# Performance work log

Measured on AMD Instinct MI355X. Metric: run time of the kernel, lower is better.

The kernel has to match this reference:

```python
"""Hybrid decoder layer: parallel head groups (short gated conv | gated linear attention) + causal ConvFFN,
with sandwich RMSNorm and adaLN conditioning on a per-sequence vector c.

Inputs:  x (BATCH, SEQ, D_MODEL) float32, c (BATCH, D_MODEL) float32, per-layer weights (leading DEPTH axis).
Output:  (BATCH, SEQ, D_MODEL).
"""
import jax, jax.numpy as jnp
from jax import lax
import numpy as np

D_MODEL = 2048
BATCH = 2
SEQ = 16384
DEPTH = 1

D_MIX = D_MODEL
CONV_W = D_MIX // 2
GLA_HEADS = 4
GLA_DV = D_MIX - CONV_W
HEAD_V = GLA_DV // GLA_HEADS
GLA_DK = GLA_DV // 2
HEAD_K = GLA_DK // GLA_HEADS
GATE_RANK = 16
GATE_TAU = 16
CHUNK = 64
CONV_K = 3
D_FF = 5632
EPS = 1e-6
D_IN = 3 * CONV_W + 2 * GLA_DK + 2 * GLA_DV + GATE_RANK


def rmsnorm(x, w):
    x32 = x.astype(jnp.float32)
    y = x32 * lax.rsqrt(jnp.mean(x32 * x32, axis=-1, keepdims=True) + EPS)
    return (y * w.astype(jnp.float32)).astype(x.dtype)


def causal_dwconv3(u, w):
    s = u.shape[1]
    up = jnp.pad(u, ((0, 0), (CONV_K - 1, 0), (0, 0)))
    return up[:, :s] * w[0] + up[:, 1:s + 1] * w[1] + up[:, 2:] * w[2]


def gla_chunked(q, k, v, log_a):
    bsz, s, h, dk = q.shape
    dv = v.shape[-1]
    nc = s // CHUNK

    def to_chunks(t):
        return t.reshape(bsz, nc, CHUNK, h, t.shape[-1]).transpose(1, 0, 3, 2, 4).astype(jnp.float32)

    mask = jnp.tril(jnp.ones((CHUNK, CHUNK), dtype=bool))[None, None, :, :, None]

    def step(state, inp):
        qc, kc, vc, gc = inp
        b = jnp.cumsum(gc, axis=2)
        diff = b[:, :, :, None, :] - b[:, :, None, :, :]
        decay = jnp.exp(jnp.where(mask, diff, -jnp.inf))
        scores = jnp.einsum('bhid,bhjd,bhijd->bhij', qc, kc, decay)
        o = jnp.einsum('bhij,bhje->bhie', scores, vc) + jnp.einsum('bhid,bhde->bhie', qc * jnp.exp(b), state)
        b_last = b[:, :, -1:, :]
        state = jnp.exp(b_last[:, :, 0, :])[..., None] * state + jnp.einsum(
            'bhjd,bhje->bhde', kc * jnp.exp(b_last - b), vc)
        return state, o

    state0 = jnp.zeros((bsz, h, dk, dv), jnp.float32)
    _, o = lax.scan(step, state0, (to_chunks(q), to_chunks(k), to_chunks(v), to_chunks(log_a)))
    return o.transpose(1, 0, 3, 2, 4).reshape(bsz, s, h, dv)


def hybrid_mixer(h, w_in, conv_w, gate_w2, gate_b, gla_norm_w, w_out):
    bsz, s, _ = h.shape
    proj = h @ w_in
    splits = np.cumsum([CONV_W, CONV_W, CONV_W, GLA_DK, GLA_DK, GLA_DV, GLA_DV])
    cb, cc, cx, q, k, v, r, a_lr = jnp.split(proj, splits, axis=-1)
    y_conv = cb * causal_dwconv3(cc * cx, conv_w)
    log_a = jax.nn.log_sigmoid((a_lr @ gate_w2 + gate_b).astype(jnp.float32)) / GATE_TAU
    q = q.reshape(bsz, s, GLA_HEADS, HEAD_K) * (HEAD_K ** -0.5)
    k = k.reshape(bsz, s, GLA_HEADS, HEAD_K)
    v = v.reshape(bsz, s, GLA_HEADS, HEAD_V)
    log_a = log_a.reshape(bsz, s, GLA_HEADS, HEAD_K)
    o = gla_chunked(q, k, v, log_a).astype(h.dtype)
    o = rmsnorm(o, gla_norm_w) * jax.nn.silu(r.reshape(bsz, s, GLA_HEADS, HEAD_V))
    y_gla = o.reshape(bsz, s, GLA_DV)
    return jnp.concatenate([y_conv, y_gla], axis=-1) @ w_out


def conv_ffn(h, w_up, ffn_conv_w, w_down):
    u = causal_dwconv3(h @ w_up, ffn_conv_w)
    g, val = jnp.split(u, 2, axis=-1)
    return (jax.nn.silu(g) * val) @ w_down


def setup_inputs(seed: int = 0) -> dict:
    key = jax.random.key(seed)
    ks = jax.random.split(key, 20)
    n = jax.random.normal
    f = jnp.float32
    L = DEPTH
    return {
        "x": n(ks[0], (BATCH, SEQ, D_MODEL), f),
        "c": n(ks[1], (BATCH, D_MODEL), f),
        "w_mod": n(ks[2], (L, D_MODEL, 6 * D_MODEL), f) * (0.5 * D_MODEL ** -0.5),
        "b_mod": 0.01 * n(ks[3], (L, 6 * D_MODEL), f),
        "mix_pre_w": 1.0 + 0.05 * n(ks[4], (L, D_MODEL), f),
        "mix_post_w": 1.0 + 0.05 * n(ks[5], (L, D_MODEL), f),
        "w_in": n(ks[6], (L, D_MODEL, D_IN), f) * D_MODEL ** -0.5,
        "conv_w": n(ks[7], (L, CONV_K, CONV_W), f) * CONV_K ** -0.5,
        "gate_w2": n(ks[8], (L, GATE_RANK, GLA_DK), f) * GATE_RANK ** -0.5,
        "gate_b": 0.01 * n(ks[9], (L, GLA_DK), f),
        "gla_norm_w": 1.0 + 0.05 * n(ks[10], (L, HEAD_V), f),
        "w_out": n(ks[11], (L, D_MIX, D_MODEL), f) * D_MIX ** -0.5,
        "ffn_pre_w": 1.0 + 0.05 * n(ks[12], (L, D_MODEL), f),
        "ffn_post_w": 1.0 + 0.05 * n(ks[13], (L, D_MODEL), f),
        "w_up": n(ks[14], (L, D_MODEL, 2 * D_FF), f) * D_MODEL ** -0.5,
        "ffn_conv_w": n(ks[15], (L, CONV_K, 2 * D_FF), f) * CONV_K ** -0.5,
        "w_down": n(ks[16], (L, D_FF, D_MODEL), f) * D_FF ** -0.5,
    }


def reference(x, c, w_mod, b_mod, mix_pre_w, mix_post_w, w_in, conv_w, gate_w2, gate_b, gla_norm_w,
              w_out, ffn_pre_w, ffn_post_w, w_up, ffn_conv_w, w_down):
    c_act = jax.nn.silu(c)
    for l in range(DEPTH):
        mod = (c_act @ w_mod[l] + b_mod[l])[:, None, :]
        sh_m, sc_m, g_m, sh_f, sc_f, g_f = jnp.split(mod, 6, axis=-1)
        h = rmsnorm(x, mix_pre_w[l]) * (1 + sc_m) + sh_m
        y = hybrid_mixer(h, w_in[l], conv_w[l], gate_w2[l], gate_b[l], gla_norm_w[l], w_out[l])
        x = x + g_m * rmsnorm(y, mix_post_w[l])
        h = rmsnorm(x, ffn_pre_w[l]) * (1 + sc_f) + sh_f
        y = conv_ffn(h, w_up[l], ffn_conv_w[l], w_down[l])
        x = x + g_f * rmsnorm(y, ffn_post_w[l])
    return x
```

## Files before the change

kernel.hip:

```cpp
#include <hip/hip_runtime.h>
#include <hip/hip_cooperative_groups.h>
#include <cstdio>
#include <cstdint>
namespace cg = cooperative_groups;
namespace pg8 {
#define PG8_LAS __attribute__((address_space(3)))
typedef unsigned short bf16_t;
typedef short bf16x8 __attribute__((ext_vector_type(8)));
typedef float f32x4 __attribute__((ext_vector_type(4)));
typedef unsigned u32x4 __attribute__((ext_vector_type(4)));
typedef unsigned u32x2 __attribute__((ext_vector_type(2)));
typedef float f32x2 __attribute__((ext_vector_type(2)));
constexpr int BM = 256, BK = 64, HALF = 128, HTB = HALF * BK * 2  , STAGE_BYTES = 8 * HTB, NXCD = 8, WGM = 8;

__host__ __device__ __forceinline__ int lds_byte(int r, int c) { const int st = (r >> 4) * 2 + (c >> 5), rr = r & 15, cc = c & 31, ob = rr * 64 + cc * 2; return st * 1024 + (ob ^ (((ob >> 9) & 1) << 5)); }
__host__ __device__ __forceinline__ void stage_rc(int b, int& R, int& C) { const int st = b / 1024, sb = b % 1024, swz = sb ^ (((sb >> 9) & 1) << 5); R = (st >> 1) * 16 + swz / 64; C = (st & 1) * 32 + (swz % 64) / 2; }
__host__ __device__ __forceinline__ int perm32(int rho) { const int n = rho >> 4, i = rho & 15; return 8 * (i >> 2) + 4 * n + (i & 3); }

struct Unit { int pm, pn; };
struct Gemm { const bf16_t* A; const bf16_t* Bt; int M, N, K; };

struct StaticOrder {
    int nM, nN, nwg, G, c;
    __host__ __device__ void init(int M, int N, int G_, int c_) { nM = M / BM; nN = N / BM; nwg = nM * nN; G = G_; c = c_; }
// ... 384 lines not shown
    for (int r = 0; r < 16; ++r) g.w2r[r] = a.in[I_GW2][r * 512 + h * 128 + d];
    g.gb = a.in[I_GB][h * 128 + d];
}
__device__ __forceinline__ void gates_compute(const GateIn& g, LAS float* aL, LAS float* tot, int tid, float (&bq)[16], float& blast) {
    if (tid < 256) *(LAS f32x4*)(aL + 4 * tid) = g.av;
    const int d = tid & 127, ig = tid >> 7;
    __syncthreads();
    float run = 0.f;
#pragma unroll
    for (int ii = 0; ii < 16; ++ii) { const LAS f32x4* ar = (const LAS f32x4*)(aL + (16 * ig + ii) * 16); float z = g.gb;
#pragma unroll
        for (int r4 = 0; r4 < 4; ++r4) { const f32x4 av = ar[r4]; z += av.x * g.w2r[4 * r4] + av.y * g.w2r[4 * r4 + 1] + av.z * g.w2r[4 * r4 + 2] + av.w * g.w2r[4 * r4 + 3]; }
        const float ls = fminf(z, 0.f) - __logf(1.0f + __expf(-fabsf(z)));
        run += ls * (1.0f / 16.0f); bq[ii] = run; }
    tot[ig * 128 + d] = run;
    __syncthreads();
    float off = 0.f, all = 0.f;
#pragma unroll
    for (int gg = 0; gg < 4; ++gg) { const float t = tot[gg * 128 + d]; all += t; off += (gg < ig) ? t : 0.f; }
#pragma unroll
    for (int ii = 0; ii < 16; ++ii) bq[ii] += off;
    blast = all;
}

__device__ __forceinline__ void phase_g1(const Args& a, LAS unsigned char* lds, int tid, int lane, int wave) {
    LAS float* aL = (LAS float*)lds; LAS float* tot = (LAS float*)(lds + 4096); LAS bf16* kdT = (LAS bf16*)(lds + 8192);
    LAS bf16* Kr = (LAS bf16*)(lds + 26624); LAS bf16* Vs = (LAS bf16*)(lds + 44032);
    const bf16* proj = (const bf16*)(a.ws + WS_PROJ); bf16* S = (bf16*)(a.ws + WS_S); float* dec = (float*)(a.ws + WS_DEC);
    const int d = tid & 127, ig = tid >> 7, r16 = lane & 15, q4 = lane >> 4;
    for (int unit = blockIdx.x; unit < 2048; unit += gridDim.x) {
        const int bh = unit >> 8, n = unit & 255, b = bh >> 2, h = bh & 3, m0 = b * SEQ + n * 64;
        float bq[16], blast;
        GateIn gin; gates_load(a, m0, h, tid, gin);
        v4u kreg[2], vreg[4];
#pragma unroll
        for (int s2 = 0; s2 < 2; ++s2) { const int c = tid + 512 * s2; kreg[s2] = *(const v4u*)(proj + (size_t)(m0 + (c >> 4)) * NIN + C_K + h * 128 + 8 * (c & 15)); }
#pragma unroll
        for (int s4 = 0; s4 < 4; ++s4) { const int c = tid + 512 * s4; vreg[s4] = *(const v4u*)(proj + (size_t)(m0 + (c >> 5)) * NIN + C_V + h * 256 + 8 * (c & 31)); }
        gates_compute(gin, aL, tot, tid, bq, blast);
#pragma unroll
        for (int s2 = 0; s2 < 2; ++s2) { const int c = tid + 512 * s2; *(LAS v4u*)(Kr + (c >> 4) * 136 + 8 * (c & 15)) = kreg[s2]; }
#pragma unroll
        for (int s4 = 0; s4 < 4; ++s4) { const int c = tid + 512 * s4; *(LAS v4u*)(Vs + (c >> 5) * 264 + 8 * (c & 31)) = vreg[s4]; }
        __syncthreads();
        { float kd[16];
#pragma unroll
          for (int ii = 0; ii < 16; ++ii) kd[ii] = bf1(Kr[(16 * ig + ii) * 136 + d]) * __expf(blast - bq[ii]);
          v4u w0, w1; w0.x = pk2(kd[0], kd[1]); w0.y = pk2(kd[2], kd[3]); w0.z = pk2(kd[4], kd[5]); w0.w = pk2(kd[6], kd[7]);
          w1.x = pk2(kd[8], kd[9]); w1.y = pk2(kd[10], kd[11]); w1.z = pk2(kd[12], kd[13]); w1.w = pk2(kd[14], kd[15]);
          *(LAS v4u*)(kdT + d * 72 + 16 * ig) = w0; *(LAS v4u*)(kdT + d * 72 + 16 * ig + 8) = w1;
          if (ig == 0) dec[unit * 128 + d] = __expf(blast); }
        bf16x8 vf[2][2];
#pragma unroll
        for (int nt = 0; nt < 2; ++nt)
#pragma unroll
            for (int ks = 0; ks < 2; ++ks)
#pragma unroll
                for (int jj = 0; jj < 8; ++jj) vf[nt][ks][jj] = (short)Vs[(32 * ks + 8 * q4 + jj) * 264 + 32 * wave + 16 * nt + r16];
        __syncthreads();
        f32x4 acc[8][2];
#pragma unroll
        for (int mt = 0; mt < 8; ++mt)
#pragma unroll
            for (int nt = 0; nt < 2; ++nt) acc[mt][nt] = (f32x4){0.f, 0.f, 0.f, 0.f};
#pragma unroll
        for (int mt = 0; mt < 8; ++mt)
#pragma unroll
            for (int ks = 0; ks < 2; ++ks) { const bf16x8 af = *(const LAS bf16x8*)(kdT + (16 * mt + r16) * 72 + 32 * ks + 8 * q4);
#pragma unroll
                for (int nt = 0; nt < 2; ++nt) acc[mt][nt] = __builtin_amdgcn_mfma_f32_16x16x32_bf16(af, vf[nt][ks], acc[mt][nt], 0, 0, 0); }
        bf16* Su = S + (size_t)unit * 32768;
#pragma unroll
        for (int mt = 0; mt < 8; ++mt)
#pragma unroll
            for (int nt = 0; nt < 2; ++nt) { v2u w; w.x = pk2(acc[mt][nt][0], acc[mt][nt][1]); w.y = pk2(acc[mt][nt][2], acc[mt][nt][3]);
                *(v2u*)(Su + (32 * wave + 16 * nt + r16) * 128 + 16 * mt + 4 * q4) = w; }
        __syncthreads();
    }
    bf16* Y = (bf16*)(a.ws + WS_H);
    for (int item = blockIdx.x; item < M / 64; item += gridDim.x) {
        const int c0 = 8 * (tid & 127), mr = item * 64 + 16 * (tid >> 7);
        float w0[8], w1[8], w2[8], p1[8], p2[8];
#pragma unroll
        for (int e = 0; e < 8; ++e) { w0[e] = a.in[I_CONVW][c0 + e]; w1[e] = a.in[I_CONVW][1024 + c0 + e]; w2[e] = a.in[I_CONVW][2048 + c0 + e]; p1[e] = 0.f; p2[e] = 0.f; }
        if ((mr & (SEQ - 1)) != 0) {
            float c1[8], x1[8]; const bf16* r2 = proj + (size_t)(mr - 2) * NIN + c0; const bf16* r1 = proj + (size_t)(mr - 1) * NIN + c0;
            unpack8(*(const v4u*)(r2 + C_CC), c1); unpack8(*(const v4u*)(r2 + C_CX), x1);
#pragma unroll
            for (int e = 0; e < 8; ++e) p2[e] = c1[e] * x1[e];
            unpack8(*(const v4u*)(r1 + C_CC), c1); unpack8(*(const v4u*)(r1 + C_CX), x1);
#pragma unroll
            for (int e = 0; e < 8; ++e) p1[e] = c1[e] * x1[e];
        }
        for (int r0 = 0; r0 < 16; r0 += 4) {
            v4u rb[4], rc[4], rx[4];
#pragma unroll
            for (int q = 0; q < 4; ++q) { const bf16* rp = proj + (size_t)(mr + r0 + q) * NIN + c0; rb[q] = *(const v4u*)(rp + C_CB); rc[q] = *(const v4u*)(rp + C_CC); rx[q] = *(const v4u*)(rp + C_CX); }
#pragma unroll
            for (int q = 0; q < 4; ++q) { float cb[8], cc[8], cx[8], o[8];
                unpack8(rb[q], cb); unpack8(rc[q], cc); unpack8(rx[q], cx);
#pragma unroll
                for (int e = 0; e < 8; ++e) { const float p0 = cc[e] * cx[e]; o[e] = cb[e] * (w0[e] * p2[e] + w1[e] * p1[e] + w2[e] * p0); p2[e] = p1[e]; p1[e] = p0; }
                *(v4u*)(Y + (size_t)(mr + r0 + q) * D + c0) = pack8(o); }
        }
    }
}

__device__ __forceinline__ void phase_g2(const Args& a, int tid) {
    unsigned* S = (unsigned*)(a.ws + WS_S); const float* dec = (const float*)(a.ws + WS_DEC);
    const int total = gridDim.x * NT;
    for (int idx = blockIdx.x * NT + tid; idx < 8 * 16384; idx += total) {
        const int bh = idx >> 14, r = idx & 16383, d0 = (2 * r) & 127;
        float s0 = 0.f, s1 = 0.f;
        for (int n0 = 0; n0 < 256; n0 += 16) {
            unsigned w[16]; f32x2 dd[16];
#pragma unroll
            for (int i = 0; i < 16; ++i) { const int unit = bh * 256 + n0 + i; w[i] = S[(size_t)unit * 16384 + r]; dd[i] = *(const f32x2*)(dec + unit * 128 + d0); }
#pragma unroll
            for (int i = 0; i < 16; ++i) { const int unit = bh * 256 + n0 + i; S[(size_t)unit * 16384 + r] = pk2(s0, s1);
                s0 = dd[i].x * s0 + bflo(w[i]); s1 = dd[i].y * s1 + bfhi(w[i]); }
        }
    }
}

__device__ __forceinline__ void phase_g3(const Args& a, LAS unsigned char* lds, int tid, int lane, int wave) {
    LAS float* aL = (LAS float*)lds; LAS float* tot = (LAS float*)(lds + 4096); LAS float* part = (LAS float*)(lds + 6144); LAS float* rstdL = (LAS float*)(lds + 8192);
    LAS bf16* Qs = (LAS bf16*)(lds + 8704); LAS bf16* Ks = (LAS bf16*)(lds + 8704 + 17408); LAS bf16* Ps = (LAS bf16*)(lds + 8704 + 2 * 17408);
    LAS bf16* Vs = (LAS bf16*)(lds + 52736); LAS bf16* Rs = (LAS bf16*)(lds + 86528);
    const bf16* proj = (const bf16*)(a.ws + WS_PROJ); const bf16* S = (const bf16*)(a.ws + WS_S); bf16* Y = (bf16*)(a.ws + WS_H);
    const int d = tid & 127, ig = tid >> 7, r16 = lane & 15, q4 = lane >> 4;
    for (int unit = blockIdx.x; unit < 2048; unit += gridDim.x) {
        const int bh = unit >> 8, n = unit & 255, b = bh >> 2, h = bh & 3, m0 = b * SEQ + n * 64;
        float bq[16], blast;
        GateIn gin; gates_load(a, m0, h, tid, gin);
        v4u qreg[2], kreg[2], vreg[4], rreg[4];
#pragma unroll
        for (int s2 = 0; s2 < 2; ++s2) { const int c = tid + 512 * s2; const bf16* rp = proj + (size_t)(m0 + (c >> 4)) * NIN + h * 128 + 8 * (c & 15); qreg[s2] = *(const v4u*)(rp + C_Q); kreg[s2] = *(const v4u*)(rp + C_K); }
#pragma unroll
        for (int s4 = 0; s4 < 4; ++s4) { const int c = tid + 512 * s4; const bf16* rp = proj + (size_t)(m0 + (c >> 5)) * NIN + h * 256 + 8 * (c & 31); vreg[s4] = *(const v4u*)(rp + C_V); rreg[s4] = *(const v4u*)(rp + C_R); }
        const bf16* Su = S + (size_t)unit * 32768;
        bf16x8 sf[4][2];
#pragma unroll
        for (int ks = 0; ks < 4; ++ks)
#pragma unroll
            for (int nt = 0; nt < 2; ++nt) sf[ks][nt] = *(const bf16x8*)(Su + (32 * wave + 16 * nt + r16) * 128 + 32 * ks + 8 * q4);
        gates_compute(gin, aL, tot, tid, bq, blast);
#pragma unroll
        for (int s2 = 0; s2 < 2; ++s2) { const int c = tid + 512 * s2; *(LAS v4u*)(Qs + (c >> 4) * 136 + 8 * (c & 15)) = qreg[s2]; *(LAS v4u*)(Ks + (c >> 4) * 136 + 8 * (c & 15)) = kreg[s2]; }
#pragma unroll
        for (int s4 = 0; s4 < 4; ++s4) { const int c = tid + 512 * s4; *(LAS v4u*)(Vs + (c >> 5) * 264 + 8 * (c & 31)) = vreg[s4]; *(LAS v4u*)(Rs + (c >> 5) * 264 + 8 * (c & 31)) = rreg[s4]; }
        __syncthreads();
#pragma unroll
        for (int ii = 0; ii < 16; ++ii) { const int i = 16 * ig + ii;
            const float qv = bf1(Qs[i * 136 + d]), kv = bf1(Ks[i * 136 + d]);
            Qs[i * 136 + d] = (bf16)(pk2(qv * 0.08838834764831845f * __expf(bq[ii]), 0.f) & 0xffffu);
            Ks[i * 136 + d] = (bf16)(pk2(kv * __expf(-bq[ii]), 0.f) & 0xffffu); }
        bf16x8 vf[2][2];
#pragma unroll
        for (int nt = 0; nt < 2; ++nt)
#pragma unroll
            for (int ks = 0; ks < 2; ++ks)
#pragma unroll
                for (int jj = 0; jj < 8; ++jj) vf[nt][ks][jj] = (short)Vs[(32 * ks + 8 * q4 + jj) * 264 + 32 * wave + 16 * nt + r16];
        __syncthreads();
#pragma unroll
        for (int tt = 0; tt < 2; ++tt) { const int t = 2 * wave + tt, it = t >> 2, jt = t & 3;
            f32x4 sc = (f32x4){0.f, 0.f, 0.f, 0.f};
            if (jt <= it) {
#pragma unroll
                for (int ks = 0; ks < 4; ++ks) { const bf16x8 af = *(const LAS bf16x8*)(Qs + (16 * it + r16) * 136 + 32 * ks + 8 * q4); const bf16x8 bf = *(const LAS bf16x8*)(Ks + (16 * jt + r16) * 136 + 32 * ks + 8 * q4);
                    sc = __builtin_amdgcn_mfma_f32_16x16x32_bf16(af, bf, sc, 0, 0, 0); } }
#pragma unroll
            for (int x = 0; x < 4; ++x) { const int i = 16 * it + 4 * q4 + x, j = 16 * jt + r16; Ps[i * 72 + j] = (bf16)(pk2(j <= i ? sc[x] : 0.f, 0.f) & 0xffffu); } }
        __syncthreads();
        f32x4 acc[4][2];
#pragma unroll
        for (int mt = 0; mt < 4; ++mt)
#pragma unroll
            for (int nt = 0; nt < 2; ++nt) acc[mt][nt] = (f32x4){0.f, 0.f, 0.f, 0.f};
#pragma unroll
        for (int ks = 0; ks < 2; ++ks)
#pragma unroll
            for (int mt = 0; mt < 4; ++mt) { const bf16x8 af = *(const LAS bf16x8*)(Ps + (16 * mt + r16) * 72 + 32 * ks + 8 * q4);
#pragma unroll
                for (int nt = 0; nt < 2; ++nt) acc[mt][nt] = __builtin_amdgcn_mfma_f32_16x16x32_bf16(af, vf[nt][ks], acc[mt][nt], 0, 0, 0); }
#pragma unroll
        for (int ks = 0; ks < 4; ++ks) {
#pragma unroll
            for (int mt = 0; mt < 4; ++mt) { const bf16x8 af = *(const LAS bf16x8*)(Qs + (16 * mt + r16) * 136 + 32 * ks + 8 * q4);
#pragma unroll
                for (int nt = 0; nt < 2; ++nt) acc[mt][nt] = __builtin_amdgcn_mfma_f32_16x16x32_bf16(af, sf[ks][nt], acc[mt][nt], 0, 0, 0); } }
#pragma unroll
        for (int mt = 0; mt < 4; ++mt)
#pragma unroll
            for (int x = 0; x < 4; ++x) { float ss = acc[mt][0][x] * acc[mt][0][x] + acc[mt][1][x] * acc[mt][1][x];
                ss += __shfl_xor(ss, 1); ss += __shfl_xor(ss, 2); ss += __shfl_xor(ss, 4); ss += __shfl_xor(ss, 8);
                if (r16 == 0) part[wave * 64 + 16 * mt + 4 * q4 + x] = ss; }
        __syncthreads();
        if (tid < 64) { float s = 0.f;
#pragma unroll
            for (int w = 0; w < 8; ++w) s += part[w * 64 + tid];
            rstdL[tid] = rsqrtf(s * (1.0f / 256.0f) + EPS); }
        __syncthreads();
#pragma unroll
        for (int nt = 0; nt < 2; ++nt) { const int e = 32 * wave + 16 * nt + r16; const float gw = a.in[I_GNW][e];
#pragma unroll
            for (int mt = 0; mt < 4; ++mt)
#pragma unroll
                for (int x = 0; x < 4; ++x) { const int i = 16 * mt + 4 * q4 + x; const float rr = bf1(Rs[i * 264 + e]);
                    const float y = acc[mt][nt][x] * rstdL[i] * gw * silu_f(rr);
                    Rs[i * 264 + e] = (bf16)(pk2(y, 0.f) & 0xffffu); } }
        __syncthreads();
#pragma unroll
        for (int s4 = 0; s4 < 4; ++s4) { const int c = tid + 512 * s4; *(v4u*)(Y + (size_t)(m0 + (c >> 5)) * D + 1024 + h * 256 + 8 * (c & 31)) = *(const LAS v4u*)(Rs + (c >> 5) * 264 + 8 * (c & 31)); }
        __syncthreads();
    }
}

__device__ __forceinline__ void phase_mid(const Args& a, int lane, int wave) {
    const float* mod = (const float*)(a.ws + WS_MOD); bf16* H = (bf16*)(a.ws + WS_H); const bf16* Yb = (const bf16*)(a.ws + WS_Y);
    const int NGW = gridDim.x * NWAVES;
    for (int rb = blockIdx.x * NWAVES + wave; rb < M / 16; rb += NGW) {
        const int m0 = rb * 16, b = m0 >> 14; const float* mb = mod + b * 12288;
        float G[4][8], A[4][8], B[4][8];
#pragma unroll
        for (int j = 0; j < 4; ++j)
#pragma unroll
            for (int e = 0; e < 8; ++e) { const int col = 512 * j + 8 * lane + e; G[j][e] = mb[4096 + col] * a.in[I_MIXPOST][col];
                A[j][e] = a.in[I_FPRE][col] * (1.0f + mb[8192 + col]); B[j][e] = mb[6144 + col]; }
        for (int r = 0; r < 16; ++r) {
            const size_t ro = (size_t)(m0 + r) * D + 8 * lane;
            float y[4][8]; float ss = 0.f;
#pragma unroll
            for (int j = 0; j < 4; ++j) { unpack8(*(const v4u*)(Yb + ro + 512 * j), y[j]);
#pragma unroll
                for (int e = 0; e < 8; ++e) ss += y[j][e] * y[j][e]; }
            const float rstd = rsqrtf(wave_sum(ss) * (1.0f / D) + EPS);
            float s2 = 0.f;
#pragma unroll
            for (int j = 0; j < 4; ++j) { const f32x4 xa = *(const f32x4*)(a.in[I_X] + ro + 512 * j), xb = *(const f32x4*)(a.in[I_X] + ro + 512 * j + 4);
#pragma unroll
                for (int e = 0; e < 8; ++e) { const float xv = (e < 4 ? xa[e & 3] : xb[e & 3]) + G[j][e] * (y[j][e] * rstd); y[j][e] = xv; s2 += xv * xv; }
                *(f32x4*)(a.out + ro + 512 * j) = (f32x4){y[j][0], y[j][1], y[j][2], y[j][3]}; *(f32x4*)(a.out + ro + 512 * j + 4) = (f32x4){y[j][4], y[j][5], y[j][6], y[j][7]}; }
            const float rstd2 = rsqrtf(wave_sum(s2) * (1.0f / D) + EPS);
#pragma unroll
            for (int j = 0; j < 4; ++j) { float o[8];
#pragma unroll
                for (int e = 0; e < 8; ++e) o[e] = y[j][e] * rstd2 * A[j][e] + B[j][e];
                *(v4u*)(H + ro + 512 * j) = pack8(o); }
        }
    }
}

__device__ __forceinline__ void phase_fixup(const Args& a, int tid) {
    const bf16* HALO = (const bf16*)(a.ws + WS_HALO); bf16* ACT = (bf16*)(a.ws + WS_ACT); const float* cw = a.in[I_FCONVW];
    const int total = gridDim.x * NT;
    for (int item = blockIdx.x * NT + tid; item < 512 * 2 * 704; item += total) {
        const int cg = item % 704, gl = item / 704, lr = gl & 1, G = gl >> 1, j0 = 8 * cg, uc = 256 * (j0 >> 7) + (j0 & 127);
        const bool first = (G & 255) == 0;
        const bf16* hc = HALO + ((size_t)G * 4 + lr) * NUP + uc;
        const bf16* h1 = lr == 0 ? HALO + ((size_t)(G - 1) * 4 + 3) * NUP + uc : HALO + ((size_t)G * 4 + 0) * NUP + uc;
        const bf16* h2 = lr == 0 ? HALO + ((size_t)(G - 1) * 4 + 2) * NUP + uc : HALO + ((size_t)(G - 1) * 4 + 3) * NUP + uc;
        float g0[8], v0[8], g1[8], v1[8], g2[8], v2[8], o[8];
        unpack8(*(const v4u*)hc, g0); unpack8(*(const v4u*)(hc + 128), v0);
#pragma unroll
        for (int e = 0; e < 8; ++e) { g1[e] = 0.f; v1[e] = 0.f; g2[e] = 0.f; v2[e] = 0.f; }
        if (!(first && lr == 0)) { unpack8(*(const v4u*)h1, g1); unpack8(*(const v4u*)(h1 + 128), v1); }
        if (!first) { unpack8(*(const v4u*)h2, g2); unpack8(*(const v4u*)(h2 + 128), v2); }
#pragma unroll
        for (int e = 0; e < 8; ++e) { const float gg = cw[j0 + e] * g2[e] + cw[NUP + j0 + e] * g1[e] + cw[2 * NUP + j0 + e] * g0[e];
            const float vv = cw[DFF + j0 + e] * v2[e] + cw[NUP + DFF + j0 + e] * v1[e] + cw[2 * NUP + DFF + j0 + e] * v0[e];
            o[e] = silu_f(gg) * vv; }
        *(v4u*)(ACT + (size_t)(G * 64 + lr) * DFF + j0) = pack8(o);
    }
}

__device__ __forceinline__ void phase_final(const Args& a, int lane, int wave) {
    const float* mod = (const float*)(a.ws + WS_MOD); const bf16* Yb = (const bf16*)(a.ws + WS_Y2);
    const int NGW = gridDim.x * NWAVES;
    for (int rb = blockIdx.x * NWAVES + wave; rb < M / 16; rb += NGW) {
        const int m0 = rb * 16, b = m0 >> 14; const float* mb = mod + b * 12288;
        float G[4][8];
#pragma unroll
        for (int j = 0; j < 4; ++j)
#pragma unroll
            for (int e = 0; e < 8; ++e) { const int col = 512 * j + 8 * lane + e; G[j][e] = mb[10240 + col] * a.in[I_FPOST][col]; }
        for (int r = 0; r < 16; ++r) {
            const size_t ro = (size_t)(m0 + r) * D + 8 * lane;
            float y[4][8]; float ss = 0.f;
#pragma unroll
            for (int j = 0; j < 4; ++j) { unpack8(*(const v4u*)(Yb + ro + 512 * j), y[j]);
#pragma unroll
                for (int e = 0; e < 8; ++e) ss += y[j][e] * y[j][e]; }
            const float rstd = rsqrtf(wave_sum(ss) * (1.0f / D) + EPS);
#pragma unroll
            for (int j = 0; j < 4; ++j) { f32x4 xa = *(const f32x4*)(a.out + ro + 512 * j), xb = *(const f32x4*)(a.out + ro + 512 * j + 4);
#pragma unroll
                for (int e = 0; e < 4; ++e) { xa[e] += G[j][e] * (y[j][e] * rstd); xb[e] += G[j][e + 4] * (y[j][e + 4] * rstd); }
                *(f32x4*)(a.out + ro + 512 * j) = xa; *(f32x4*)(a.out + ro + 512 * j + 4) = xb; }
        }
    }
}

constexpr int N_PHASES = 12;
#ifndef REP_GEMM
#define REP_GEMM 1
#endif
#ifndef REP_A
#define REP_A 1
#endif
#ifndef REP_B
#define REP_B 1
#endif
#ifndef REP_C
#define REP_C 1
#endif
__global__ void __launch_bounds__(NT, 2) fwd_kernel(Args args) {
    extern __shared__ __attribute__((aligned(16))) unsigned char lds_raw[];
    LAS unsigned char* lds = (LAS unsigned char*)lds_raw;
    const int tid = threadIdx.x, lane = tid & 63, wave = __builtin_amdgcn_readfirstlane(tid >> 6);
    const int lo = args.ph_lo, hi = args.ph_hi; unsigned char* ws = args.ws;
#define IN(k) (lo <= (k) && (k) < hi)
#define SEAM(k) do { if (IN(k) && IN((k) + 1)) { asm volatile("s_waitcnt vmcnt(0) lgkmcnt(0)" ::: "memory"); cg::this_grid().sync(); } } while (0)
    if (IN(0)) { for (int rep = 0; rep < REP_A; ++rep) { phase_prologue(args, lds, tid, lane, wave); __syncthreads(); } } SEAM(0);
    if (IN(1)) { for (int rep = 0; rep < REP_A; ++rep) { phase_h1(args, lane, wave); __syncthreads(); } } SEAM(1);
    if (IN(2)) { pg8::Gemm g{(const bf16*)(ws + WS_H), (const bf16*)(ws + WS_WIN), M, NIN, D}; pg8::StaticOrder S; S.init(M, NIN, gridDim.x, blockIdx.x);
        pg8::EpiB16 E{(bf16*)(ws + WS_PROJ), NIN};
        _Pragma("unroll") for (int rep = 0; rep < REP_GEMM; ++rep) { pg8::gemm_phase<pg8::EpiB16, pg8::StaticOrder, true, true>(lds, g, S, E); __syncthreads(); } } SEAM(2);
    if (IN(3)) { for (int rep = 0; rep < REP_B; ++rep) { phase_g1(args, lds, tid, lane, wave); __syncthreads(); } } SEAM(3);
    if (IN(4)) { phase_g2(args, tid); } SEAM(4);
    if (IN(5)) { for (int rep = 0; rep < REP_B; ++rep) { phase_g3(args, lds, tid, lane, wave); __syncthreads(); } } SEAM(5);
    if (IN(6)) { pg8::Gemm g{(const bf16*)(ws + WS_H), (const bf16*)(ws + WS_WOUT), M, D, D}; pg8::StaticOrder S; S.init(M, D, gridDim.x, blockIdx.x);
        pg8::EpiB16 E{(bf16*)(ws + WS_Y), D};
        _Pragma("unroll") for (int rep = 0; rep < REP_GEMM; ++rep) { pg8::gemm_phase<pg8::EpiB16, pg8::StaticOrder, true, true>(lds, g, S, E); __syncthreads(); } } SEAM(6);
    if (IN(7)) { for (int rep = 0; rep < REP_A; ++rep) { phase_mid(args, lane, wave); __syncthreads(); } } SEAM(7);
    if (IN(8)) { pg8::Gemm g{(const bf16*)(ws + WS_H), (const bf16*)(ws + WS_WUP), M, NUP, D}; pg8::StaticOrder S; S.init(M, NUP, gridDim.x, blockIdx.x);
        pg8::EpiConvGate E{(bf16*)(ws + WS_ACT), (bf16*)(ws + WS_HALO), args.in[I_FCONVW]};
        _Pragma("unroll") for (int rep = 0; rep < REP_GEMM; ++rep) { pg8::gemm_phase<pg8::EpiConvGate, pg8::StaticOrder, true, true>(lds, g, S, E); __syncthreads(); } } SEAM(8);
    if (IN(9)) { phase_fixup(args, tid); } SEAM(9);
    if (IN(10)) { pg8::Gemm g{(const bf16*)(ws + WS_ACT), (const bf16*)(ws + WS_WDN), M, D, DFF}; pg8::StaticOrder S; S.init(M, D, gridDim.x, blockIdx.x);
        pg8::EpiB16 E{(bf16*)(ws + WS_Y2), D};
        _Pragma("unroll") for (int rep = 0; rep < REP_GEMM; ++rep) { pg8::gemm_phase<pg8::EpiB16, pg8::StaticOrder, true, true>(lds, g, S, E); __syncthreads(); } } SEAM(10);
    if (IN(11)) { phase_final(args, lane, wave); }
#undef IN
#undef SEAM
}

#ifndef N_LAUNCH_MODE
#define N_LAUNCH_MODE 1
#endif
extern "C" void kernel_launch(void* const* d_in, const int* in_sizes, int n_in, void* d_out, int out_size, void* d_ws, size_t ws_size, hipStream_t stream) {
    static int grid = 0;
    if (grid == 0) {
        if (n_in != 17 || out_size != M * D || ws_size < WS_END) { fprintf(stderr, "kernel_launch: unexpected shapes (n_in %d out %d ws %zu)\n", n_in, out_size, ws_size); grid = -1; return; }
        int dev = 0, cus = 0, per_cu = 0;
        hipGetDevice(&dev); hipDeviceGetAttribute(&cus, hipDeviceAttributeMultiprocessorCount, dev);
        hipFuncSetAttribute((const void*)fwd_kernel, hipFuncAttributeMaxDynamicSharedMemorySize, LDS_BYTES);
        hipOccupancyMaxActiveBlocksPerMultiprocessor(&per_cu, (const void*)fwd_kernel, NT, LDS_BYTES);
        if (per_cu < 1) { fprintf(stderr, "kernel_launch: occupancy query says %d blocks per CU\n", per_cu); per_cu = 1; }
        (void)hipGetLastError();
        grid = cus * per_cu;
        fprintf(stderr, "kernel_launch: grid %d (cus %d x %d)\n", grid, cus, per_cu);
    }
    if (grid < 0) return;
    Args a{};
    for (int i = 0; i < 17; ++i) a.in[i] = (const float*)d_in[i];
    a.out = (float*)d_out; a.ws = (unsigned char*)d_ws;
#if N_LAUNCH_MODE == 1
    a.ph_lo = 0; a.ph_hi = N_PHASES;
    void* kargs[] = {&a};
    hipError_t e = hipLaunchCooperativeKernel((const void*)fwd_kernel, dim3(grid), dim3(NT), kargs, LDS_BYTES, stream);
    if (e != hipSuccess) fprintf(stderr, "cooperative launch failed: %s (grid %d)\n", hipGetErrorString(e), grid);
#else
    for (int p = 0; p < N_PHASES; ++p) { a.ph_lo = p; a.ph_hi = p + 1; hipLaunchKernelGGL(fwd_kernel, dim3(grid), dim3(NT), LDS_BYTES, stream, a); }
#endif
}
```

Before: 3.767 ms.

## Replace cooperative grid sync with hierarchical per-XCD atomic barrier

Swaps cg::this_grid().sync() at phase seams for a custom two-level barrier. Blocks first arrive on a per-XCD counter, then one leader per XCD arrives on a top-level counter, and the others spin on generation words. The goal is to cut the cost of cross-die atomics in grid-wide syncs on the multi-XCD GPU. It adds a workspace memset before each launch and a spin timeout. It also risks overlapping with workspace data if the first 16KB of ws is in use.

```diff
diff --git a/kernel.hip b/kernel.hip
--- a/kernel.hip
+++ b/kernel.hip
@@ -710,6 +710,75 @@
     }
 }
 
+#define RLX_AGENT __ATOMIC_RELAXED, __HIP_MEMORY_SCOPE_AGENT
+#define XB_TMO      128
+#define XB_XCNT(j)  (256  + 64 * (j))
+#define XB_XSUB(j)  (1280 + 64 * (j))
+#define XB_XGEN(j)  (2304 + 64 * (j))
+#define XB_TOP      3328
+#define XB_TOPGEN   3392
+#define XCD_BAR_WORDS 3456
+#define XB_SPIN_CAP (1u << 18)
+
+__device__ __forceinline__ unsigned xb_ld(unsigned* p)              { return __hip_atomic_load(p, __ATOMIC_RELAXED, __HIP_MEMORY_SCOPE_AGENT); }
+__device__ __forceinline__ unsigned xb_add(unsigned* p, unsigned v) { return __hip_atomic_fetch_add(p, v, __ATOMIC_RELAXED, __HIP_MEMORY_SCOPE_AGENT); }
+__device__ __forceinline__ unsigned xb_xcc_id() { return (unsigned)__builtin_amdgcn_s_getreg((3 << 11) | 20) & 0xFu; }
+#define XB_SPIN(cond, bar) do { unsigned _sp = 0; while (cond) { __builtin_amdgcn_s_sleep(1); \
+    if ((++_sp & 255u) == 0u) { if (xb_ld(&(bar)[XB_TMO])) break; if (_sp > XB_SPIN_CAP) { atomicAdd(&(bar)[XB_TMO], 1u); break; } } } } while (0)
+
+struct XcdBarrier {
+    unsigned* bar; unsigned x;
+    volatile LAS unsigned* st;
+};
+
+__device__ __forceinline__ XcdBarrier xcd_barrier_post(unsigned* bar, volatile LAS unsigned* st) {
+    XcdBarrier b; b.bar = bar; b.x = xb_xcc_id(); b.st = st;
+    if (threadIdx.x == 0) (void)xb_add(&bar[XB_XCNT(b.x)], 1u);
+    return b;
+}
+__device__ __forceinline__ void xcd_barrier_complete(unsigned* bar, unsigned x, unsigned& nloc, unsigned& nx) {
+    const unsigned G = gridDim.x * gridDim.y * gridDim.z;
+    unsigned sum, cnt, mine, sp = 0u;
+    for (;;) {
+        sum = 0u; cnt = 0u; mine = 0u;
+#pragma unroll
+        for (unsigned j = 0; j < 16; ++j) { const unsigned c = xb_ld(&bar[XB_XCNT(j)]); sum += c; cnt += (c > 0u) ? 1u : 0u; mine = (j == x) ? c : mine; }
+        if (sum == G) break;
+        __builtin_amdgcn_s_sleep(1);
+        if ((++sp & 255u) == 0u) { if (xb_ld(&bar[XB_TMO])) break; if (sp > XB_SPIN_CAP) { atomicAdd(&bar[XB_TMO], 1u); break; } }
+    }
+    nloc = mine > 0u ? mine : 1u; nx = cnt > 0u ? cnt : 1u;
+}
+
+__device__ __forceinline__ void xcd_barrier(const XcdBarrier& b) {
+    asm volatile("s_waitcnt vmcnt(0)" ::: "memory");
+    __syncthreads();
+    if (threadIdx.x == 0) {
+        unsigned* bar = b.bar;
+        __builtin_amdgcn_s_waitcnt(0);
+        unsigned nloc = b.st[0], nx = b.st[1];
+        if (nloc == 0u) { xcd_barrier_complete(bar, b.x, nloc, nx); b.st[0] = nloc; b.st[1] = nx; }
+        const unsigned old = xb_add(&bar[XB_XSUB(b.x)], 1u);
+        const unsigned gen = old / nloc;
+        if (old + 1u == (gen + 1u) * nloc) {
+            __builtin_amdgcn_fence(__ATOMIC_RELEASE, "agent");
+            asm volatile("s_waitcnt vmcnt(0)" ::: "memory");
+            const unsigned og = xb_add(&bar[XB_TOP], 1u);
+            const unsigned tg = og / nx;
+            if (og + 1u == (tg + 1u) * nx) xb_add(&bar[XB_TOPGEN], 1u);
+            else XB_SPIN(xb_ld(&bar[XB_TOPGEN]) == tg, bar);
+            __builtin_amdgcn_fence(__ATOMIC_ACQUIRE, "agent");
+            xb_add(&bar[XB_XGEN(b.x)], 1u);
+            asm volatile("s_waitcnt vmcnt(0)" ::: "memory");
+        } else {
+            XB_SPIN(xb_ld(&bar[XB_XGEN(b.x)]) == gen, bar);
+            __builtin_amdgcn_fence(__ATOMIC_ACQUIRE, "agent");
+            asm volatile("s_waitcnt vmcnt(0)" ::: "memory");
+        }
+    }
+    __syncthreads();
+}
+
 constexpr int N_PHASES = 12;
 #ifndef REP_GEMM
 #define REP_GEMM 1
@@ -728,8 +797,14 @@
     LAS unsigned char* lds = (LAS unsigned char*)lds_raw;
     const int tid = threadIdx.x, lane = tid & 63, wave = __builtin_amdgcn_readfirstlane(tid >> 6);
     const int lo = args.ph_lo, hi = args.ph_hi; unsigned char* ws = args.ws;
+    volatile LAS unsigned* bst = (volatile LAS unsigned*)(lds + LDS_BYTES - 64);
+    if (tid < 2) bst[tid] = 0u;
+    __syncthreads();
+    XcdBarrier xbar; xbar.bar = (unsigned*)ws; xbar.x = 0; xbar.st = nullptr;
+    if (hi - lo > 1) xbar = xcd_barrier_post((unsigned*)ws, bst);
+    if (lo < 0) cg::this_grid().sync();
 #define IN(k) (lo <= (k) && (k) < hi)
-#define SEAM(k) do { if (IN(k) && IN((k) + 1)) { asm volatile("s_waitcnt vmcnt(0) lgkmcnt(0)" ::: "memory"); cg::this_grid().sync(); } } while (0)
+#define SEAM(k) do { if (IN(k) && IN((k) + 1)) { xcd_barrier(xbar); } } while (0)
     if (IN(0)) { for (int rep = 0; rep < REP_A; ++rep) { phase_prologue(args, lds, tid, lane, wave); __syncthreads(); } } SEAM(0);
     if (IN(1)) { for (int rep = 0; rep < REP_A; ++rep) { phase_h1(args, lane, wave); __syncthreads(); } } SEAM(1);
     if (IN(2)) { pg8::Gemm g{(const bf16*)(ws + WS_H), (const bf16*)(ws + WS_WIN), M, NIN, D}; pg8::StaticOrder S; S.init(M, NIN, gridDim.x, blockIdx.x);
@@ -776,6 +851,7 @@
     a.out = (float*)d_out; a.ws = (unsigned char*)d_ws;
 #if N_LAUNCH_MODE == 1
     a.ph_lo = 0; a.ph_hi = N_PHASES;
+    (void)hipMemsetAsync(d_ws, 0, 16384, stream);
     void* kargs[] = {&a};
     hipError_t e = hipLaunchCooperativeKernel((const void*)fwd_kernel, dim3(grid), dim3(NT), kargs, LDS_BYTES, stream);
     if (e != hipSuccess) fprintf(stderr, "cooperative launch failed: %s (grid %d)\n", hipGetErrorString(e), grid);
```

Result: faster. 3.561 ms (-5.5%).
